# Optimization experiments

Measured on AMD Instinct MI355X. Metric: run time of the kernel, lower is better.

The kernel has to match this reference:

```python
"""Hybrid chunk-causal streaming-encoder trunk: 4 layers of parallel head groups.

Each layer is one sub-layer with a single mixer:
  x <- x + g(c) * W_out( concat[ FoX(h) * silu(gate_fox), MLA(h) * silu(gate_mla) ] )
  h  = RMSNorm(x) * (1 + scale(c)) + shift(c)
The FoX group holds 8 forgetting-attention heads and the MLA group holds 8
multi-head latent attention heads. One combined input projection feeds both groups
and one output projection merges them. A final RMSNorm closes the trunk.

Inputs:
  x         (BATCH, SEQ, D_MODEL) float32   residual stream
  c         (BATCH, D_MODEL)      float32   per-sequence conditioning vector
  positions (BATCH, SEQ)          int32     absolute frame positions (stream offset + index)
  per-layer parameters stacked on a leading DEPTH axis, plus final_g (D_MODEL,)
Output:
  (BATCH, SEQ, D_MODEL)
"""
import jax, jax.numpy as jnp
from jax import lax
import numpy as np

D_MODEL = 1024
BATCH = 8
SEQ = 4096
DEPTH = 4

CHUNK = 64
Q_BLOCK = 128

D_MIX = D_MODEL
FOX_HEADS = 8
FOX_HEAD_DIM = 64
FOX_W = FOX_HEADS * FOX_HEAD_DIM
MLA_HEADS = 8
MLA_NOPE = 64
MLA_ROPE = 32
MLA_V = 64
MLA_W = MLA_HEADS * MLA_V
Q_LORA = 256
KV_LORA = 128
ROPE_THETA = 10000.0
EPS = 1e-6

IN_SIZES = (FOX_W, FOX_W, FOX_W, FOX_HEADS, FOX_W,
            Q_LORA, KV_LORA, MLA_ROPE, MLA_W)
N_IN = FOX_W * 4 + FOX_HEADS + Q_LORA + KV_LORA + MLA_ROPE + MLA_W


def rms_norm(x, g):
    xf = x.astype(jnp.float32)
    y = xf * lax.rsqrt(jnp.mean(xf * xf, axis=-1, keepdims=True) + EPS) * g.astype(jnp.float32)
    return y.astype(x.dtype)


def to_blocks(a):
    b, s = a.shape[0], a.shape[1]
    return a.reshape((b, s // Q_BLOCK, Q_BLOCK) + a.shape[2:]).swapaxes(0, 1)


def from_blocks(a):
    nb, b, qb = a.shape[0], a.shape[1], a.shape[2]
    return a.swapaxes(0, 1).reshape((b, nb * qb) + a.shape[3:])


def apply_rope(t, cos, sin):
    tf = t.astype(jnp.float32)
    t1, t2 = jnp.split(tf, 2, axis=-1)
    out = jnp.concatenate([t1 * cos - t2 * sin, t2 * cos + t1 * sin], axis=-1)
    return out.astype(t.dtype)


def fox_attention(q, k, v, log_f):
    """Forgetting attention. q,k,v (B,S,H,Dh); log_f (B,S,H) float32.
    logit[t,s] = q_t.k_s / sqrt(Dh) + sum_{s<j<=t} log f_j, for s <= t (per-frame causal)."""
    s_len = q.shape[1]
    cum = jnp.cumsum(log_f, axis=1)
    cum_k = cum.transpose(0, 2, 1)
    key_idx = jnp.arange(s_len)
    scale = FOX_HEAD_DIM ** -0.5

    def block(args):
        qb, cum_qb, start = args
        s = jnp.einsum('bqhd,bkhd->bhqk', qb, k, preferred_element_type=jnp.float32) * scale
        s = s + cum_qb.transpose(0, 2, 1)[..., None] - cum_k[:, :, None, :]
        q_idx = start + jnp.arange(Q_BLOCK)
        mask = key_idx[None, :] <= q_idx[:, None]
        p = jax.nn.softmax(jnp.where(mask, s, -jnp.inf), axis=-1)
        return jnp.einsum('bhqk,bkhd->bqhd', p.astype(v.dtype), v)

    starts = jnp.arange(s_len // Q_BLOCK, dtype=jnp.int32) * Q_BLOCK
    out = lax.map(block, (to_blocks(q), to_blocks(cum), starts))
    return from_blocks(out)


def mla_attention(q_nope, q_rope, k_nope, k_rope, v):
    """Latent attention with decoupled rotary key, block-causal over CHUNK-sized chunks.
    q_nope/k_nope (B,S,H,NOPE); q_rope (B,S,H,ROPE); k_rope (B,S,ROPE) shared; v (B,S,H,V)."""
    s_len = q_nope.shape[1]
    key_chunk = jnp.arange(s_len) // CHUNK
    scale = (MLA_NOPE + MLA_ROPE) ** -0.5

    def block(args):
        qn, qr, start = args
        s = jnp.einsum('bqhd,bkhd->bhqk', qn, k_nope, preferred_element_type=jnp.float32)
        s = s + jnp.einsum('bqhr,bkr->bhqk', qr, k_rope, preferred_element_type=jnp.float32)
        q_chunk = (start + jnp.arange(Q_BLOCK)) // CHUNK
        mask = key_chunk[None, :] <= q_chunk[:, None]
        p = jax.nn.softmax(jnp.where(mask, s * scale, -jnp.inf), axis=-1)
        return jnp.einsum('bhqk,bkhd->bqhd', p.astype(v.dtype), v)

    starts = jnp.arange(s_len // Q_BLOCK, dtype=jnp.int32) * Q_BLOCK
    out = lax.map(block, (to_blocks(q_nope), to_blocks(q_rope), starts))
    return from_blocks(out)


def setup_inputs(seed: int = 0) -> dict:
    key = jax.random.key(seed)
    ks = jax.random.split(key, 16)
    f32 = jnp.float32
    x = jax.random.normal(ks[0], (BATCH, SEQ, D_MODEL), f32)
    c = jax.random.normal(ks[1], (BATCH, D_MODEL), f32)
    offset = jax.random.randint(ks[2], (BATCH,), 0, 16, dtype=jnp.int32) * CHUNK
    positions = (offset[:, None] + jnp.arange(SEQ, dtype=jnp.int32)[None, :]).astype(jnp.int32)
    norm_g = 1.0 + 0.02 * jax.random.normal(ks[3], (DEPTH, D_MODEL), f32)
    w_ada = 0.5 * jax.random.normal(ks[4], (DEPTH, D_MODEL, 3 * D_MODEL), f32) * D_MODEL ** -0.5
    b_ada = 0.02 * jax.random.normal(ks[5], (DEPTH, 3 * D_MODEL), f32)
    w_in = jax.random.normal(ks[6], (DEPTH, D_MODEL, N_IN), f32) * D_MODEL ** -0.5
    b_f = jax.random.uniform(ks[7], (DEPTH, FOX_HEADS), f32, 1.0, 4.0)
    q_norm_g = 1.0 + 0.02 * jax.random.normal(ks[8], (DEPTH, Q_LORA), f32)
    w_uq = jax.random.normal(ks[9], (DEPTH, Q_LORA, MLA_HEADS * (MLA_NOPE + MLA_ROPE)), f32) * Q_LORA ** -0.5
    kv_norm_g = 1.0 + 0.02 * jax.random.normal(ks[10], (DEPTH, KV_LORA), f32)
    w_ukv = jax.random.normal(ks[11], (DEPTH, KV_LORA, MLA_HEADS * (MLA_NOPE + MLA_V)), f32) * KV_LORA ** -0.5
    w_out = jax.random.normal(ks[12], (DEPTH, D_MIX, D_MODEL), f32) * D_MIX ** -0.5
    final_g = 1.0 + 0.02 * jax.random.normal(ks[13], (D_MODEL,), f32)
    return {"x": x, "c": c, "positions": positions, "norm_g": norm_g, "w_ada": w_ada,
            "b_ada": b_ada, "w_in": w_in, "b_f": b_f, "q_norm_g": q_norm_g, "w_uq": w_uq,
            "kv_norm_g": kv_norm_g, "w_ukv": w_ukv, "w_out": w_out, "final_g": final_g}


def reference(x, c, positions, norm_g, w_ada, b_ada, w_in, b_f, q_norm_g, w_uq,
              kv_norm_g, w_ukv, w_out, final_g):
    b, s_len, _ = x.shape
    splits = [int(i) for i in np.cumsum(IN_SIZES)[:-1]]

    inv_freq = 1.0 / (ROPE_THETA ** (jnp.arange(0, MLA_ROPE, 2, dtype=jnp.float32) / MLA_ROPE))
    ang = positions.astype(jnp.float32)[..., None] * inv_freq
    cos, sin = jnp.cos(ang), jnp.sin(ang)

    c_act = jax.nn.silu(c)
    for l in range(DEPTH):
        mod = c_act @ w_ada[l] + b_ada[l]
        shift, scale, gate = jnp.split(mod, 3, axis=-1)
        h = rms_norm(x, norm_g[l]) * (1.0 + scale[:, None, :]) + shift[:, None, :]

        z = h @ w_in[l]
        fq, fk, fv, ff, fg, q_lat, kv_lat, k_r, mg = jnp.split(z, splits, axis=-1)

        log_f = jax.nn.log_sigmoid(ff.astype(jnp.float32) + b_f[l].astype(jnp.float32))
        y_fox = fox_attention(fq.reshape(b, s_len, FOX_HEADS, FOX_HEAD_DIM),
                              fk.reshape(b, s_len, FOX_HEADS, FOX_HEAD_DIM),
                              fv.reshape(b, s_len, FOX_HEADS, FOX_HEAD_DIM), log_f)
        y_fox = y_fox.reshape(b, s_len, FOX_W) * jax.nn.silu(fg)

        q = (rms_norm(q_lat, q_norm_g[l]) @ w_uq[l]).reshape(b, s_len, MLA_HEADS, MLA_NOPE + MLA_ROPE)
        q_nope, q_rope = q[..., :MLA_NOPE], q[..., MLA_NOPE:]
        q_rope = apply_rope(q_rope, cos[:, :, None, :], sin[:, :, None, :])
        kv = (rms_norm(kv_lat, kv_norm_g[l]) @ w_ukv[l]).reshape(b, s_len, MLA_HEADS, MLA_NOPE + MLA_V)
        k_nope, v = kv[..., :MLA_NOPE], kv[..., MLA_NOPE:]
        k_rope = apply_rope(k_r, cos, sin)
        y_mla = mla_attention(q_nope, q_rope, k_nope, k_rope, v)
        y_mla = y_mla.reshape(b, s_len, MLA_W) * jax.nn.silu(mg)

        y = jnp.concatenate([y_fox, y_mla], axis=-1) @ w_out[l]
        x = x + gate[:, None, :] * y

    return rms_norm(x, final_g)
```

## Files before the change

kernel.hip:

```cpp
#include <hip/hip_runtime.h>
#include <hip/hip_cooperative_groups.h>
#include <cstdio>
#include <cstdint>
#include <cmath>
namespace cg = cooperative_groups;
__device__ __forceinline__ int otid(int wave_s) { int l; asm volatile("v_mbcnt_lo_u32_b32 %0, -1, 0\n\tv_mbcnt_hi_u32_b32 %0, -1, %0" : "=v"(l)); int w = wave_s; asm volatile("" : "+s"(w)); return (w << 6) | l; }
namespace pg8 {
#define PG8_LAS __attribute__((address_space(3)))
typedef unsigned short bf16_t;
typedef short bf16x8 __attribute__((ext_vector_type(8)));
typedef float f32x4 __attribute__((ext_vector_type(4)));
typedef unsigned u32x4 __attribute__((ext_vector_type(4)));
constexpr int BM = 256, BK = 64, HALF = 128, HTB = HALF * BK * 2  , STAGE_BYTES = 8 * HTB, NXCD = 8, WGM = 8;

__host__ __device__ __forceinline__ int lds_byte(int r, int c) { const int st = (r >> 4) * 2 + (c >> 5), rr = r & 15, cc = c & 31, ob = rr * 64 + cc * 2; return st * 1024 + (ob ^ (((ob >> 9) & 1) << 5)); }
__host__ __device__ __forceinline__ void stage_rc(int b, int& R, int& C) { const int st = b / 1024, sb = b % 1024, swz = sb ^ (((sb >> 9) & 1) << 5); R = (st >> 1) * 16 + swz / 64; C = (st & 1) * 32 + (swz % 64) / 2; }
__host__ __device__ __forceinline__ int perm32(int rho) { const int n = rho >> 4, i = rho & 15; return 8 * (i >> 2) + 4 * n + (i & 3); }

struct Unit { int pm, pn; };
struct Gemm { const bf16_t* A; const bf16_t* Bt; int M, N, K; };

struct StaticOrder {
    int nM, nN, nwg, G, c;
    __host__ __device__ void init(int M, int N, int G_, int c_) { nM = M / BM; nN = N / BM; nwg = nM * nN; G = G_; c = c_; }
// ... 68 lines not shown
            const char* a1 = cA + (size_t)(t + 1) * kstep;
            const char* a2 = last ? nA : cA + (size_t)(t + 2) * kstep; const char* b2 = last ? nB : cB + (size_t)(t + 2) * kstep;
            const char* a3 = a2 + kstep; const char* b3 = b2 + kstep;
            if (last && has_next) S.a_ready(nxt);
            if constexpr (SP2) {
            PG8_LDB(B0, 0, 0); PG8_LDB(B1, 0, 1); PG8_SCHED; PG8_LDA(At, 0, 0); PG8_STAGE(PG8_SA(1, 1), a1 + hstep, voffA);
            PG8_WAIT_V(8); PG8_WAIT_L(0); PG8_BAR; PG8_MMA(0, 0, At, B0); PG8_MMA(0, 1, At, B1); PG8_BAR; PG8_SCHED;
            PG8_LDA(At, 0, 1); PG8_STAGE(PG8_SB(0, 0), b2, voffB); PG8_STAGE(PG8_SB(0, 1), b2 + hstep, voffB); PG8_STAGE(PG8_SA(0, 0), a2, voffA);
            PG8_WAIT_V(8); PG8_WAIT_L(0); PG8_BAR; PG8_MMA(1, 0, At, B0); PG8_MMA(1, 1, At, B1); PG8_BAR; PG8_SCHED;
            PG8_LDB(B0, 1, 0); PG8_LDB(B1, 1, 1); PG8_SCHED; PG8_LDA(At, 1, 0); PG8_STAGE(PG8_SA(0, 1), a2 + hstep, voffA);
            PG8_WAIT_V(8); PG8_WAIT_L(0); PG8_BAR; PG8_MMA(0, 0, At, B0); PG8_MMA(0, 1, At, B1); PG8_BAR; PG8_SCHED;
            PG8_LDA(At, 1, 1); PG8_STAGE(PG8_SB(1, 0), b3, voffB); PG8_STAGE(PG8_SB(1, 1), b3 + hstep, voffB); PG8_STAGE(PG8_SA(1, 0), a3, voffA);
            PG8_WAIT_V(8); PG8_WAIT_L(0); PG8_BAR; PG8_MMA(1, 0, At, B0); PG8_MMA(1, 1, At, B1); PG8_BAR; PG8_SCHED;
            } else {
            PG8_LDB(B0, 0, 0); PG8_SCHED; PG8_LDA(At, 0, 0); PG8_STAGE(PG8_SA(1, 1), a1 + hstep, voffA);
            PG8_WAIT_L(8); PG8_BAR; PG8_WAIT_L(0); PG8_MMA(0, 0, At, B0); PG8_BAR; PG8_SCHED;
            PG8_LDB(B1, 0, 1); PG8_STAGE(PG8_SB(0, 0), b2, voffB);
            PG8_BAR; PG8_WAIT_L(0); PG8_MMA(0, 1, At, B1); PG8_BAR;
            PG8_LDA(At, 0, 1); PG8_STAGE(PG8_SA(0, 0), a2, voffA);
            PG8_BAR; PG8_WAIT_L(0); PG8_MMA(1, 0, At, B0); PG8_BAR; PG8_SCHED;
            PG8_STAGE(PG8_SB(0, 1), b2 + hstep, voffB);
            PG8_WAIT_V(6); PG8_BAR; PG8_MMA(1, 1, At, B1); PG8_BAR;
            PG8_LDB(B0, 1, 0); PG8_SCHED; PG8_LDA(At, 1, 0); PG8_STAGE(PG8_SA(0, 1), a2 + hstep, voffA);
            PG8_WAIT_L(8); PG8_BAR; PG8_WAIT_L(0); PG8_MMA(0, 0, At, B0); PG8_BAR; PG8_SCHED;
            PG8_LDB(B1, 1, 1); PG8_STAGE(PG8_SB(1, 0), b3, voffB);
            PG8_BAR; PG8_WAIT_L(0); PG8_MMA(0, 1, At, B1); PG8_BAR;
            PG8_LDA(At, 1, 1); PG8_STAGE(PG8_SA(1, 0), a3, voffA);
            PG8_BAR; PG8_WAIT_L(0); PG8_MMA(1, 0, At, B0); PG8_BAR; PG8_SCHED;
            PG8_STAGE(PG8_SB(1, 1), b3 + hstep, voffB);
            PG8_WAIT_V(6); PG8_BAR; PG8_MMA(1, 1, At, B1); PG8_BAR;
            }
        }
        if constexpr (ALIGN_EPI) { if (wr == 0) PG8_BAR; }
        if constexpr (!Epi::AFTER_DRAIN) { int fr2 = fr, fq2 = fq; asm volatile("" : "+v"(fr2), "+v"(fq2)); E(acc, cur, wr, wc, fr2, fq2); S.done(cur); }
        if (!has_next) break;
#pragma unroll
        for (int a = 0; a < 2; ++a)
#pragma unroll
            for (int b = 0; b < 2; ++b)
#pragma unroll
                for (int m = 0; m < 4; ++m)
#pragma unroll
                    for (int n = 0; n < 2; ++n) acc[a][b][m][n] = (f32x4){0.f, 0.f, 0.f, 0.f};
        cur = nxt; cA = nA; cB = nB; ++ui;
        if constexpr (ALIGN_EPI) { if (wr == 1) PG8_BAR; }
    }
    PG8_WAIT_V(0);
    if constexpr (!ALIGN_EPI) { if (wr == 0) PG8_BAR; }
    PG8_BAR;
    if constexpr (Epi::AFTER_DRAIN) { E.fused(acc, cur, wr, wc, fr, fq, lds, wid, lane); S.done(cur); }
#undef PG8_SA
#undef PG8_SB
#undef PG8_STAGE
#undef PG8_LDA
#undef PG8_LDB
#undef PG8_MMA
#undef PG8_WAIT_V
#undef PG8_WAIT_L
#undef PG8_BAR
#undef PG8_SCHED
}
}

#define LAS __attribute__((address_space(3)))
typedef unsigned short bf16_t;
typedef short bf16x8 __attribute__((ext_vector_type(8)));
typedef float f32x4 __attribute__((ext_vector_type(4)));
typedef float f32x16 __attribute__((ext_vector_type(16)));
typedef unsigned u32x4 __attribute__((ext_vector_type(4)));
typedef unsigned u32x2 __attribute__((ext_vector_type(2)));
typedef short v4i16_t __attribute__((ext_vector_type(4)));

constexpr int NB = 8, SEQ = 4096, DM = 1024, DEPTH = 4, MTOK = NB * SEQ, NIN = 2984, NINP = 3072;
constexpr float EPS_ = 1e-6f, LOG2E = 1.4426950408889634f;
constexpr float C2F = 0.125f * LOG2E;
constexpr float C2M = 0.10206207261596575f * LOG2E;
constexpr int LDS_BYTES = 132096;

constexpr size_t MiB = 1u << 20;
constexpr size_t WS_WIN = 2 * MiB, WS_WOUT = 26 * MiB, WS_WUQ = 34 * MiB, WS_WUKV = 36 * MiB, WS_MOD = 37 * MiB, WS_COS = 38 * MiB, WS_SIN = 40 * MiB,
                 WS_LOGF = 42 * MiB, WS_CUM = 43 * MiB, WS_SSQQ = 44 * MiB, WS_SSQK = 45 * MiB, WS_H = 48 * MiB, WS_QF = 112 * MiB, WS_KF = 144 * MiB,
                 WS_VF = 176 * MiB, WS_GATE = 208 * MiB, WS_QLAT = 272 * MiB, WS_KVLAT = 288 * MiB, WS_KR = 296 * MiB, WS_QM = 298 * MiB, WS_KM = 346 * MiB,
                 WS_VM = 378 * MiB, WS_END = 410 * MiB;

__device__ __forceinline__ unsigned f2bf(float f) { unsigned u = __builtin_bit_cast(unsigned, f); return (u + 0x7fffu + ((u >> 16) & 1u)) >> 16; }
typedef float f32x2_t __attribute__((ext_vector_type(2))); typedef __bf16 bf16x2_t __attribute__((ext_vector_type(2)));
__device__ __forceinline__ unsigned cvtpk_s(float lo, float hi) { f32x2_t v = {lo, hi}; bf16x2_t b = __builtin_convertvector(v, bf16x2_t); return __builtin_bit_cast(unsigned, b); }
__device__ __forceinline__ unsigned pk2(float lo, float hi) { return cvtpk_s(lo, hi); }
__device__ __forceinline__ float bf2f(bf16_t v) { return __builtin_bit_cast(float, (unsigned)v << 16); }
__device__ __forceinline__ u32x2 pk4(f32x4 v) { u32x2 w; w.x = pk2(v[0], v[1]); w.y = pk2(v[2], v[3]); return w; }
__device__ __forceinline__ float silu_f(float v) { return v * __builtin_amdgcn_rcpf(1.f + __builtin_amdgcn_exp2f(-1.4426950408889634f * v)); }
__device__ __forceinline__ f32x4 silu4(f32x4 v) { return (f32x4){silu_f(v[0]), silu_f(v[1]), silu_f(v[2]), silu_f(v[3])}; }
__device__ __forceinline__ float logsig_f(float x) { return fminf(x, 0.f) - log1pf(expf(-fabsf(x))); }
__device__ __forceinline__ float shx(float v, int mask, int lane) { return __builtin_bit_cast(float, __builtin_amdgcn_ds_bpermute((lane ^ mask) << 2, __builtin_bit_cast(int, v))); }
__device__ __forceinline__ float shup(float v, int off, int lane) { return __builtin_bit_cast(float, __builtin_amdgcn_ds_bpermute(((lane - off) & 63) << 2, __builtin_bit_cast(int, v))); }
__device__ __forceinline__ float wave_sum(float v, int lane) {
#pragma unroll
    for (int o = 1; o < 64; o <<= 1) v += shx(v, o, lane);
    return v;
}
#define LDS_WAIT() asm volatile("s_waitcnt lgkmcnt(0)" ::: "memory")


#define XB_TMO      128
#define XB_XCNT(j)  (256  + 64 * (j))
#define XB_XSUB(j)  (1280 + 64 * (j))
#define XB_XGEN(j)  (2304 + 64 * (j))
#define XB_TOP      3328
#define XB_TOPGEN   3392
#define XCD_BAR_WORDS 3456
#define XB_SPIN_CAP (1u << 18)
__device__ __forceinline__ unsigned xb_ld(unsigned* p)              { return __hip_atomic_load(p, __ATOMIC_RELAXED, __HIP_MEMORY_SCOPE_AGENT); }
__device__ __forceinline__ unsigned xb_add(unsigned* p, unsigned v) { return __hip_atomic_fetch_add(p, v, __ATOMIC_RELAXED, __HIP_MEMORY_SCOPE_AGENT); }
__device__ __forceinline__ unsigned xb_xcc_id() { return (unsigned)__builtin_amdgcn_s_getreg((3 << 11) | 20) & 0xFu; }
#define XB_SPIN(cond, bar) do { unsigned _sp = 0; while (cond) { __builtin_amdgcn_s_sleep(1); \
    if ((++_sp & 255u) == 0u) { if (xb_ld(&(bar)[XB_TMO])) break; if (_sp > XB_SPIN_CAP) { atomicAdd(&(bar)[XB_TMO], 1u); break; } } } } while (0)
__device__ __forceinline__ void xcd_barrier_complete(unsigned* bar, unsigned x, unsigned& nloc, unsigned& nx) {
    const unsigned G = gridDim.x * gridDim.y * gridDim.z;
    unsigned sum, cnt, mine, sp = 0u;
    for (;;) {
        sum = 0u; cnt = 0u; mine = 0u;
#pragma unroll
        for (unsigned j = 0; j < 16; ++j) { const unsigned c = xb_ld(&bar[XB_XCNT(j)]); sum += c; cnt += (c > 0u) ? 1u : 0u; mine = (j == x) ? c : mine; }
        if (sum == G) break;
        __builtin_amdgcn_s_sleep(1);
        if ((++sp & 255u) == 0u) { if (xb_ld(&bar[XB_TMO])) break; if (sp > XB_SPIN_CAP) { atomicAdd(&bar[XB_TMO], 1u); break; } }
    }
    nloc = mine > 0u ? mine : 1u; nx = cnt > 0u ? cnt : 1u;
}
__device__ __forceinline__ void xcd_barrier(unsigned* bar, volatile LAS unsigned* st, int tid) {
    asm volatile("s_waitcnt vmcnt(0)" ::: "memory");
    __syncthreads();
    if (tid == 0) {
        const unsigned x = xb_xcc_id();
        __builtin_amdgcn_s_waitcnt(0);
        unsigned nloc = st[0], nx = st[1];
        if (nloc == 0u) { xcd_barrier_complete(bar, x, nloc, nx); st[0] = nloc; st[1] = nx; }
        const unsigned old = xb_add(&bar[XB_XSUB(x)], 1u);
        const unsigned gen = old / nloc;
        if (old + 1u == (gen + 1u) * nloc) {
            __builtin_amdgcn_fence(__ATOMIC_RELEASE, "agent");
            asm volatile("s_waitcnt vmcnt(0)" ::: "memory");
            const unsigned og = xb_add(&bar[XB_TOP], 1u);
            const unsigned tg = og / nx;
            if (og + 1u == (tg + 1u) * nx) xb_add(&bar[XB_TOPGEN], 1u);
            else XB_SPIN(xb_ld(&bar[XB_TOPGEN]) == tg, bar);
            __builtin_amdgcn_fence(__ATOMIC_ACQUIRE, "agent");
            xb_add(&bar[XB_XGEN(x)], 1u);
            asm volatile("s_waitcnt vmcnt(0)" ::: "memory");
        } else {
            XB_SPIN(xb_ld(&bar[XB_XGEN(x)]) == gen, bar);
            __builtin_amdgcn_fence(__ATOMIC_ACQUIRE, "agent");
            asm volatile("s_waitcnt vmcnt(0)" ::: "memory");
        }
    }
    __syncthreads();
}

using pg8::Unit;
struct EpiIn {
    static constexpr bool PERM = false, AFTER_DRAIN = false;
    unsigned char* ws; const float* BF;
    __device__ __forceinline__ void operator()(const f32x4 (&acc)[2][2][4][2], const Unit& u, int wr, int wc, int fr, int fq) const {
        const int row0 = u.pm * 256 + wr * 64 + fr;
        bf16_t* QF = (bf16_t*)(ws + WS_QF); bf16_t* GATE = (bf16_t*)(ws + WS_GATE); bf16_t* QLAT = (bf16_t*)(ws + WS_QLAT); bf16_t* KVLAT = (bf16_t*)(ws + WS_KVLAT); bf16_t* KR = (bf16_t*)(ws + WS_KR);
        float* LOGF = (float*)(ws + WS_LOGF); float* SSQQ = (float*)(ws + WS_SSQQ); float* SSQK = (float*)(ws + WS_SSQK); const float* COS = (const float*)(ws + WS_COS); const float* SIN = (const float*)(ws + WS_SIN);
// ... 88 lines not shown
        float rs[2][4];
#pragma unroll
        for (int ai = 0; ai < 2; ++ai)
#pragma unroll
            for (int m = 0; m < 4; ++m) { const f32x4 s = *(const f32x4*)(SSQ + (size_t)(row0 + ai * 128 + m * 16) * 4); rs[ai][m] = rsqrtf(((s[0] + s[1]) + (s[2] + s[3])) * (1.f / 256.f) + EPS_) * C2M; }
#pragma unroll
        for (int bj = 0; bj < 2; ++bj) {
            const int gcol = u.pn * 256 + bj * 128 + wc * 32; const bool rope = ((gcol >> 5) % 3) == 2;
#pragma unroll
            for (int ai = 0; ai < 2; ++ai)
#pragma unroll
                for (int m = 0; m < 4; ++m) { const size_t row = (size_t)(row0 + ai * 128 + m * 16);
                    f32x4 v0 = acc[ai][bj][m][0] * rs[ai][m], v1 = acc[ai][bj][m][1] * rs[ai][m];
                    if (rope) { const f32x4 cs = *(const f32x4*)(COS + row * 16 + 4 * fq), sn = *(const f32x4*)(SIN + row * 16 + 4 * fq);
                        const f32x4 o1 = v0 * cs - v1 * sn, o2 = v1 * cs + v0 * sn; v0 = o1; v1 = o2; }
                    bf16_t* rp = QM + row * 768 + gcol + 4 * fq; *(u32x2*)(rp) = pk4(v0); *(u32x2*)(rp + 16) = pk4(v1); if (m & 1) asm volatile("" ::: "memory"); }
        }
    }
};
struct EpiKV {
    static constexpr bool PERM = false, AFTER_DRAIN = false;
    unsigned char* ws;
    __device__ __forceinline__ void operator()(const f32x4 (&acc)[2][2][4][2], const Unit& u, int wr, int wc, int fr, int fq) const {
        const int row0 = u.pm * 256 + wr * 64 + fr;
        const float* SSQ = (const float*)(ws + WS_SSQK); bf16_t* KM = (bf16_t*)(ws + WS_KM);
        float rs[2][4];
#pragma unroll
        for (int ai = 0; ai < 2; ++ai)
#pragma unroll
            for (int m = 0; m < 4; ++m) { const f32x4 s = *(const f32x4*)(SSQ + (size_t)(row0 + ai * 128 + m * 16) * 4); rs[ai][m] = rsqrtf(((s[0] + s[1]) + (s[2] + s[3])) * (1.f / 128.f) + EPS_); }
#pragma unroll
        for (int bj = 0; bj < 2; ++bj) {
            const int gcol = u.pn * 256 + bj * 128 + wc * 32; const int head = gcol >> 7, within = gcol & 127;
            bf16_t* base = KM + (within < 64 ? (size_t)0 : (size_t)((WS_VM - WS_KM) / 2)); const int c0 = head * 64 + (within & 63) + 4 * fq;
#pragma unroll
            for (int ai = 0; ai < 2; ++ai)
#pragma unroll
                for (int m = 0; m < 4; ++m) { bf16_t* rp = base + (size_t)(row0 + ai * 128 + m * 16) * 512 + c0;
#pragma unroll
                    for (int n = 0; n < 2; ++n) *(u32x2*)(rp + 16 * n) = pk4(acc[ai][bj][m][n] * rs[ai][m]); }
        }
    }
};
struct EpiOut {
    static constexpr bool PERM = false, AFTER_DRAIN = false;
    const float* XIN; float* XOUT; const float* MODG;
    __device__ __forceinline__ void operator()(const f32x4 (&acc)[2][2][4][2], const Unit& u, int wr, int wc, int fr, int fq) const {
        const int row0 = u.pm * 256 + wr * 64 + fr; const int b = (u.pm * 256) >> 12;
#pragma unroll
        for (int bj = 0; bj < 2; ++bj) {
            const int col = u.pn * 256 + bj * 128 + wc * 32 + 4 * fq;
            const f32x4 g0 = *(const f32x4*)(MODG + (size_t)b * 3072 + col), g1 = *(const f32x4*)(MODG + (size_t)b * 3072 + col + 16);
            f32x4 xi[2][4][2];
#pragma unroll
            for (int ai = 0; ai < 2; ++ai)
#pragma unroll
                for (int m = 0; m < 4; ++m) { const size_t off = (size_t)(row0 + ai * 128 + m * 16) * 1024 + col; xi[ai][m][0] = *(const f32x4*)(XIN + off); xi[ai][m][1] = *(const f32x4*)(XIN + off + 16); }
#pragma unroll
            for (int ai = 0; ai < 2; ++ai)
#pragma unroll
                for (int m = 0; m < 4; ++m) { const size_t off = (size_t)(row0 + ai * 128 + m * 16) * 1024 + col;
                    *(f32x4*)(XOUT + off) = xi[ai][m][0] + g0 * acc[ai][bj][m][0]; *(f32x4*)(XOUT + off + 16) = xi[ai][m][1] + g1 * acc[ai][bj][m][1]; }
            asm volatile("" ::: "memory");
        }
    }
};

__device__ __forceinline__ int crow(int r, int hi) { return (r & 3) + 8 * (r >> 2) + 4 * hi; }
__device__ __forceinline__ bf16x8 vtr2(const LAS unsigned char* p) {
    const v4i16_t lo = __builtin_amdgcn_ds_read_tr16_b64_v4i16((LAS v4i16_t*)p), hi = __builtin_amdgcn_ds_read_tr16_b64_v4i16((LAS v4i16_t*)(p + 512));
    return (bf16x8){lo[0], lo[1], lo[2], lo[3], hi[0], hi[1], hi[2], hi[3]};
}
constexpr int AT_KBUF = 13312, AT_OFF_V = 2 * AT_KBUF, AT_OFF_CK = AT_OFF_V + 2 * 8192, AT_OFF_WS = AT_OFF_CK + 512;

template <bool MLA>
__device__ __forceinline__ void attn_unit(LAS unsigned char* lds, int b, int h, int qb, unsigned char* ws, int wave_s) {
    constexpr int DQK = MLA ? 96 : 64, NDS = DQK / 16, KROW = MLA ? 208 : 144, QP = MLA ? 768 : 512;
    const bf16_t* Q = (const bf16_t*)(ws + (MLA ? WS_QM : WS_QF)); const bf16_t* K = (const bf16_t*)(ws + (MLA ? WS_KM : WS_KF)); const bf16_t* V = (const bf16_t*)(ws + (MLA ? WS_VM : WS_VF));
    const bf16_t* KRp = (const bf16_t*)(ws + WS_KR); const float* CUM = (const float*)(ws + WS_CUM); const bf16_t* GATE = (const bf16_t*)(ws + WS_GATE); bf16_t* Y = (bf16_t*)(ws + WS_H);
    const int tid = otid(wave_s), lane = tid & 63, r32 = lane & 31, hi = lane >> 5; const int wid = __builtin_amdgcn_readfirstlane(tid >> 6);
    const int par = 0;
    const int q0 = qb * 256, qw0 = q0 + wid * 32; const size_t rowbase = (size_t)b * SEQ;
    const int NT = q0 / 64 + 4;
    bf16x8 qr[NDS];
    { const bf16_t* qp = Q + (rowbase + qw0 + r32) * QP + h * DQK + hi * 8;
#pragma unroll
      for (int ds = 0; ds < NDS; ++ds) qr[ds] = *(const bf16x8*)(qp + ds * 16); }
    const int krow = tid >> 3, kch = tid & 7;
    const bf16_t* kgu = K + rowbase * 512 + h * 64; const unsigned koff = (unsigned)(krow * 512 + kch * 8); const int kdst = krow * KROW + kch * 16;
    const bf16_t* krgu = KRp + rowbase * 32; const unsigned kroff = (unsigned)((tid >> 2) * 32 + (tid & 3) * 8); const int krdst = (tid >> 2) * KROW + 128 + (tid & 3) * 16;
    const int vdh = tid >> 8, vrow = (tid >> 2) & 63, vc4 = tid & 3;
    const bf16_t* vgu = V + rowbase * 512 + h * 64; const unsigned voff = (unsigned)(vrow * 512 + vdh * 32 + vc4 * 8); const int vdst = AT_OFF_V + vdh * 4096 + vrow * 64 + vc4 * 16;
    const float* ckgu = CUM + (size_t)(b * 8 + h) * SEQ; const unsigned ckoff = (unsigned)(tid & 63);
    u32x4 kreg, krreg = (u32x4){0u, 0u, 0u, 0u}, vreg; float ckreg = 0.f;
#define AT_LOADK(t) do { kreg = *(const u32x4*)(kgu + (size_t)(t) * 64 * 512 + koff); \
        if (MLA) { if (tid < 256) krreg = *(const u32x4*)(krgu + (size_t)(t) * 64 * 32 + kroff); } else { if (tid < 64) ckreg = -ckgu[(size_t)(t) * 64 + ckoff]; } } while (0)
#define AT_STOREK(bf) do { *(LAS u32x4*)(lds + (bf) * AT_KBUF + kdst) = kreg; \
        if (MLA) { if (tid < 256) *(LAS u32x4*)(lds + (bf) * AT_KBUF + krdst) = krreg; } else { if (tid < 64) *(LAS float*)(lds + AT_OFF_CK + (bf) * 256 + tid * 4) = ckreg; } } while (0)
#define AT_LOADV(t) do { vreg = *(const u32x4*)(vgu + (size_t)(t) * 64 * 512 + voff); } while (0)
#define AT_STOREV(bf) do { *(LAS u32x4*)(lds + (bf) * 8192 + vdst) = vreg; } while (0)
    float mhat = -1e30f, lsum = 0.f; f32x16 o0 = {}, o1 = {};
    const int vb = AT_OFF_V + ((lane >> 4) & 1) * 32 + (lane & 3) * 8 + (4 * hi + ((lane & 15) >> 2)) * 64;
#define AT_QK(P0, P1, t_, MASKOK) do { const int bf_ = (t_) & 1; \
        if (!MLA) { _Pragma("unroll") for (int g = 0; g < 4; ++g) { const f32x4 c0 = *(const LAS f32x4*)(lds + AT_OFF_CK + bf_ * 256 + (8 * g + 4 * hi) * 4), c1 = *(const LAS f32x4*)(lds + AT_OFF_CK + bf_ * 256 + (32 + 8 * g + 4 * hi) * 4); \
                _Pragma("unroll") for (int e = 0; e < 4; ++e) { P0[4 * g + e] = c0[e]; P1[4 * g + e] = c1[e]; } } } \
        else { P0 = (f32x16){}; P1 = (f32x16){}; } \
        const LAS unsigned char* kb_ = lds + bf_ * AT_KBUF + r32 * KROW + hi * 16; \
        _Pragma("unroll") for (int ds = 0; ds < NDS; ++ds) { \
            const bf16x8 kf0 = *(const LAS bf16x8*)(kb_ + ds * 32), kf1 = *(const LAS bf16x8*)(kb_ + 32 * KROW + ds * 32); \
            P0 = __builtin_amdgcn_mfma_f32_32x32x16_bf16(kf0, qr[ds], P0, 0, 0, 0); \
            P1 = __builtin_amdgcn_mfma_f32_32x32x16_bf16(kf1, qr[ds], P1, 0, 0, 0); } \
        if (MASKOK && !MLA && (t_) * 64 + 63 > qw0) { const int q_ = qw0 + r32; \
            _Pragma("unroll") for (int r = 0; r < 16; ++r) { const int kv = (t_) * 64 + crow(r, hi); if (kv > q_) P0[r] = -INFINITY; if (kv + 32 > q_) P1[r] = -INFINITY; } } } while (0)
#define AT_QKF(P0, P1, t_, MASKOK) do { const int bf_ = (t_) & 1; \
        if (!MLA) { _Pragma("unroll") for (int g = 0; g < 4; ++g) { const f32x4 c0 = *(const LAS f32x4*)(lds + AT_OFF_CK + bf_ * 256 + (8 * g + 4 * hi) * 4), c1 = *(const LAS f32x4*)(lds + AT_OFF_CK + bf_ * 256 + (32 + 8 * g + 4 * hi) * 4); \
                _Pragma("unroll") for (int e = 0; e < 4; ++e) { P0[4 * g + e] = c0[e]; P1[4 * g + e] = c1[e]; } } } \
        else { P0 = (f32x16){}; P1 = (f32x16){}; } \
        const LAS unsigned char* kb_ = lds + bf_ * AT_KBUF + r32 * KROW + hi * 16; \
        _Pragma("unroll") for (int hb = 0; hb < 2; ++hb) { bf16x8 kf_[NDS]; \
            _Pragma("unroll") for (int d2 = 0; d2 < NDS / 2; ++d2) { const int ds = hb * (NDS / 2) + d2; kf_[2 * d2] = *(const LAS bf16x8*)(kb_ + ds * 32); kf_[2 * d2 + 1] = *(const LAS bf16x8*)(kb_ + 32 * KROW + ds * 32); } \
            __builtin_amdgcn_sched_barrier(0); \
            _Pragma("unroll") for (int d2 = 0; d2 < NDS / 2; ++d2) { const int ds = hb * (NDS / 2) + d2; \
                P0 = __builtin_amdgcn_mfma_f32_32x32x16_bf16(kf_[2 * d2], qr[ds], P0, 0, 0, 0); \
                P1 = __builtin_amdgcn_mfma_f32_32x32x16_bf16(kf_[2 * d2 + 1], qr[ds], P1, 0, 0, 0); } } \
        if (MASKOK && !MLA && (t_) * 64 + 63 > qw0) { const int q_ = qw0 + r32; \
            _Pragma("unroll") for (int r = 0; r < 16; ++r) { const int kv = (t_) * 64 + crow(r, hi); if (kv > q_) P0[r] = -INFINITY; if (kv + 32 > q_) P1[r] = -INFINITY; } } } while (0)
#define AT_SMPV(P0, P1, t_) do { const int bf_ = (t_) & 1; \
        float ra = fmaxf(fmaxf(P0[0], P0[1]), P1[0]), rb = fmaxf(fmaxf(P0[2], P0[3]), P1[1]); ra = fmaxf(fmaxf(ra, P1[2]), P1[3]); \
        _Pragma("unroll") for (int r = 4; r < 16; r += 4) { ra = fmaxf(fmaxf(ra, P0[r]), P0[r + 1]); rb = fmaxf(fmaxf(rb, P0[r + 2]), P0[r + 3]); ra = fmaxf(fmaxf(ra, P1[r]), P1[r + 1]); rb = fmaxf(fmaxf(rb, P1[r + 2]), P1[r + 3]); } \
        float rm = fmaxf(ra, rb); { auto rr = __builtin_amdgcn_permlane32_swap(__float_as_uint(rm), __float_as_uint(rm), false, false); rm = fmaxf(__uint_as_float(rr[0]), __uint_as_float(rr[1])); } \
        if (__any(rm > mhat + 16.f)) { \
            const float mnew = fmaxf(mhat, rm), alpha = __builtin_amdgcn_exp2f(mhat - mnew); \
            lsum *= alpha; mhat = mnew; \
            _Pragma("unroll") for (int r = 0; r < 16; ++r) { o0[r] *= alpha; o1[r] *= alpha; } } \
        float sacc = 0.f; \
        _Pragma("unroll") for (int r = 0; r < 16; ++r) { P0[r] = __builtin_amdgcn_exp2f(P0[r] - mhat); P1[r] = __builtin_amdgcn_exp2f(P1[r] - mhat); sacc += P0[r] + P1[r]; } \
        lsum += sacc; \
        u32x4 pw[4]; \
        _Pragma("unroll") for (int s = 0; s < 2; ++s) { \
            pw[s]     = (u32x4){cvtpk_s(P0[8 * s], P0[8 * s + 1]), cvtpk_s(P0[8 * s + 2], P0[8 * s + 3]), cvtpk_s(P0[8 * s + 4], P0[8 * s + 5]), cvtpk_s(P0[8 * s + 6], P0[8 * s + 7])}; \
            pw[2 + s] = (u32x4){cvtpk_s(P1[8 * s], P1[8 * s + 1]), cvtpk_s(P1[8 * s + 2], P1[8 * s + 3]), cvtpk_s(P1[8 * s + 4], P1[8 * s + 5]), cvtpk_s(P1[8 * s + 6], P1[8 * s + 7])}; } \
        const LAS unsigned char* vp_ = lds + vb + bf_ * 8192; \
        _Pragma("unroll") for (int s = 0; s < 4; ++s) { \
            const bf16x8 pa = __builtin_bit_cast(bf16x8, pw[s]); \
            const bf16x8 v0 = vtr2(vp_ + s * 1024), v1 = vtr2(vp_ + 4096 + s * 1024); \
            o0 = __builtin_amdgcn_mfma_f32_32x32x16_bf16(v0, pa, o0, 0, 0, 0); \
            o1 = __builtin_amdgcn_mfma_f32_32x32x16_bf16(v1, pa, o1, 0, 0, 0); } } while (0)
#define AT_STEP(PAR, C0, C1, N0, N1, t_) do { \
        if ((t_) + 2 < NT) AT_LOADK((t_) + 2); if ((t_) + 1 < NT) AT_LOADV((t_) + 1); \
        const bool actN_ = ((t_) + 1 < NT) && (((t_) + 1) * 64 <= qw0), actC_ = ((t_) * 64 <= qw0); \
        __builtin_amdgcn_sched_barrier(0); \
        if (PAR == 0) { if (actN_) AT_QK(N0, N1, (t_) + 1, true); if (actC_) AT_SMPV(C0, C1, t_); } \
        else          { if (actC_) AT_SMPV(C0, C1, t_); if (actN_) AT_QK(N0, N1, (t_) + 1, true); } \
        __builtin_amdgcn_sched_barrier(0); \
        if ((t_) + 2 < NT) AT_STOREK((t_) & 1); if ((t_) + 1 < NT) AT_STOREV(((t_) + 1) & 1); \
        __syncthreads(); } while (0)
#define AT_STEADY(PAR, C0, C1, N0, N1, t_) do { \
        AT_LOADK((t_) + 2); AT_LOADV((t_) + 1); \
        __builtin_amdgcn_sched_barrier(0); \
        if (PAR == 0) { AT_QKF(N0, N1, (t_) + 1, false); AT_SMPV(C0, C1, t_); } \
        else          { AT_SMPV(C0, C1, t_); AT_QK(N0, N1, (t_) + 1, false); \
            _Pragma("unroll") for (int i_ = 0; i_ < 2 * NDS; ++i_) { __builtin_amdgcn_sched_group_barrier(0x002, 12, 0); __builtin_amdgcn_sched_group_barrier(0x008, 1, 0); } } \
        __builtin_amdgcn_sched_barrier(0); \
        AT_STOREK((t_) & 1); AT_STOREV(((t_) + 1) & 1); \
        __syncthreads(); } while (0)
    f32x16 sa0, sa1, sb0, sb1;
    __syncthreads();
    AT_LOADK(0); AT_LOADV(0); AT_STOREK(0); AT_STOREV(0); AT_LOADK(1); AT_STOREK(1);
    __syncthreads();
    AT_QK(sa0, sa1, 0, true);
    __syncthreads();
    int t = 0;
    if (par == 0) {
        for (; t + 6 < NT; t += 2) { AT_STEADY(0, sa0, sa1, sb0, sb1, t); AT_STEADY(0, sb0, sb1, sa0, sa1, t + 1); }
        for (; t < NT; t += 2) { AT_STEP(0, sa0, sa1, sb0, sb1, t); AT_STEP(0, sb0, sb1, sa0, sa1, t + 1); }
    } else {
        for (; t + 6 < NT; t += 2) { AT_STEADY(1, sa0, sa1, sb0, sb1, t); AT_STEADY(1, sb0, sb1, sa0, sa1, t + 1); }
        for (; t < NT; t += 2) { AT_STEP(1, sa0, sa1, sb0, sb1, t); AT_STEP(1, sb0, sb1, sa0, sa1, t + 1); }
    }
#undef AT_LOADK
#undef AT_STOREK
#undef AT_LOADV
#undef AT_STOREV
#undef AT_QK
#undef AT_QKF
#undef AT_SMPV
#undef AT_STEP
#undef AT_STEADY
    float lt; { auto rr = __builtin_amdgcn_permlane32_swap(__float_as_uint(lsum), __float_as_uint(lsum), false, false); lt = __uint_as_float(rr[0]) + __uint_as_float(rr[1]); }
    const float rl = __builtin_amdgcn_rcpf(lt);
    const size_t ob = (rowbase + qw0 + r32) * 1024 + (MLA ? 512 : 0) + h * 64 + 4 * hi;
#pragma unroll
    for (int g = 0; g < 4; ++g) {
        const u32x2 ga = *(const u32x2*)(GATE + ob + 8 * g), gb = *(const u32x2*)(GATE + ob + 32 + 8 * g);
        f32x4 a = (f32x4){o0[4 * g], o0[4 * g + 1], o0[4 * g + 2], o0[4 * g + 3]} * rl, c = (f32x4){o1[4 * g], o1[4 * g + 1], o1[4 * g + 2], o1[4 * g + 3]} * rl;
        a = a * (f32x4){__builtin_bit_cast(float, ga.x << 16), __builtin_bit_cast(float, ga.x & 0xffff0000u), __builtin_bit_cast(float, ga.y << 16), __builtin_bit_cast(float, ga.y & 0xffff0000u)};
        c = c * (f32x4){__builtin_bit_cast(float, gb.x << 16), __builtin_bit_cast(float, gb.x & 0xffff0000u), __builtin_bit_cast(float, gb.y << 16), __builtin_bit_cast(float, gb.y & 0xffff0000u)};
        *(u32x2*)(Y + ob + 8 * g) = pk4(a); *(u32x2*)(Y + ob + 32 + 8 * g) = pk4(c);
    }
}

template <int MODE>
__device__ __forceinline__ void transpose_item(const float* __restrict__ W, int K, int Nsrc, int Ndst, bf16_t* __restrict__ WT, const float* __restrict__ kscale, LAS float* scr, int item, int lane) {
    const int nblk = Ndst / 32, kb = item / nblk, nb = item % nblk, k0 = 64 * kb, n0 = 32 * nb;
    const int nd = n0 + (lane & 31); int ns = nd; bool valid = true;
    if (MODE == 1) { if (nd < 1536) ns = nd; else if (nd < 2976) ns = nd + 8; else if (nd < 2984) ns = nd - 1440; else { ns = 0; valid = false; } }
#pragma unroll 32
    for (int i = 0; i < 32; ++i) { const int kk = 2 * i + (lane >> 5); float v = valid ? W[(size_t)(k0 + kk) * Nsrc + ns] : 0.f; if (kscale) v *= kscale[k0 + kk]; scr[kk * 33 + (lane & 31)] = v; }
    LDS_WAIT();
    const int c = lane & 7;
#pragma unroll
    for (int j = 0; j < 4; ++j) { const int n = (lane >> 3) + 8 * j; const LAS float* s = scr + (8 * c) * 33 + n;
        u32x4 o; o.x = pk2(s[0 * 33], s[1 * 33]); o.y = pk2(s[2 * 33], s[3 * 33]); o.z = pk2(s[4 * 33], s[5 * 33]); o.w = pk2(s[6 * 33], s[7 * 33]);
        *(u32x4*)(WT + (size_t)(n0 + n) * K + k0 + 8 * c) = o; }
    LDS_WAIT();
}

struct Args { const void* in[14]; float* out; unsigned char* ws; };

__global__ void __launch_bounds__(512) mk_fwd(Args args) {
    extern __shared__ __attribute__((aligned(16))) unsigned char smem[];
    LAS unsigned char* lds = (LAS unsigned char*)smem;
    cg::grid_group grid = cg::this_grid();
    const int wave_s = __builtin_amdgcn_readfirstlane((int)threadIdx.x >> 6);
    const int G = gridDim.x, bx = blockIdx.x, NGW = G * 8;
    unsigned char* ws = args.ws; float* X = args.out;
    float* MOD = (float*)(ws + WS_MOD);
    unsigned* bar = (unsigned*)ws;
    volatile LAS unsigned* bst = (volatile LAS unsigned*)(lds + 131072);
    { const int t0 = otid(wave_s); if (t0 < 2) bst[t0] = 0u; __syncthreads(); if (t0 == 0) (void)xb_add(&bar[XB_XCNT(xb_xcc_id())], 1u); }
#define GRID_BAR() xcd_barrier(bar, bst, otid(wave_s))

    {
        const int tid = otid(wave_s), lane = tid & 63; const int wave = __builtin_amdgcn_readfirstlane(tid >> 6); const int gw = bx * 8 + wave;
        const float* c_in = (const float*)args.in[1]; const int* pos_in = (const int*)args.in[2];
        const float* w_ada = (const float*)args.in[4]; const float* b_ada = (const float*)args.in[5];
        const float* w_in = (const float*)args.in[6]; const float* q_norm_g = (const float*)args.in[8];
        const float* w_uq = (const float*)args.in[9]; const float* kv_norm_g = (const float*)args.in[10]; const float* w_ukv = (const float*)args.in[11];
        const float* w_out = (const float*)args.in[12];
        bf16_t* WIN = (bf16_t*)(ws + WS_WIN); bf16_t* WOUT = (bf16_t*)(ws + WS_WOUT); bf16_t* WUQ = (bf16_t*)(ws + WS_WUQ); bf16_t* WUKV = (bf16_t*)(ws + WS_WUKV);
        float* COS = (float*)(ws + WS_COS); float* SIN = (float*)(ws + WS_SIN);
        for (int unit = bx; unit < DEPTH * 48; unit += G) {
            LAS float* cact = (LAS float*)lds; LAS float* red = (LAS float*)(lds + 32768);
            const int l = unit / 48, n = (unit % 48) * 64 + lane;
            for (int i = tid; i < NB * DM; i += 512) cact[i] = silu_f(c_in[i]);
            __syncthreads();
            float a[8];
#pragma unroll
            for (int b = 0; b < 8; ++b) a[b] = 0.f;
            const float* wp = w_ada + ((size_t)l * DM + 128 * wave) * 3072 + n;
#pragma unroll 16
            for (int kk = 0; kk < 128; ++kk) { const float wv = wp[(size_t)kk * 3072];
#pragma unroll
                for (int b = 0; b < 8; ++b) a[b] += cact[b * DM + 128 * wave + kk] * wv; }
#pragma unroll
            for (int b = 0; b < 8; ++b) red[(wave * 8 + b) * 64 + lane] = a[b];
            __syncthreads();
            { float s = b_ada[l * 3072 + n];
#pragma unroll
              for (int w2 = 0; w2 < 8; ++w2) s += red[(w2 * 8 + wave) * 64 + lane];
              MOD[(size_t)(l * 8 + wave) * 3072 + n] = s; }
            __syncthreads();
        }
        { LAS float* scr = (LAS float*)(lds + 49152) + wave * (64 * 33);
          constexpr int I_IN = 16 * 96, I_OUT = 16 * 32, I_UQ = 4 * 24, I_UKV = 2 * 32, I_L = I_IN + I_OUT + I_UQ + I_UKV;
          for (int it = gw; it < DEPTH * I_L; it += NGW) {
              const int l = it / I_L; int r = it % I_L;
              if (r < I_IN) { transpose_item<1>(w_in + (size_t)l * DM * NIN, DM, NIN, NINP, WIN + (size_t)l * NINP * DM, nullptr, scr, r, lane); continue; } r -= I_IN;
              if (r < I_OUT) { transpose_item<0>(w_out + (size_t)l * DM * DM, DM, DM, DM, WOUT + (size_t)l * DM * DM, nullptr, scr, r, lane); continue; } r -= I_OUT;
              if (r < I_UQ) { transpose_item<0>(w_uq + (size_t)l * 256 * 768, 256, 768, 768, WUQ + (size_t)l * 768 * 256, q_norm_g + l * 256, scr, r, lane); continue; } r -= I_UQ;
              transpose_item<0>(w_ukv + (size_t)l * 128 * 1024, 128, 1024, 1024, WUKV + (size_t)l * 1024 * 128, kv_norm_g + l * 128, scr, r, lane);
          } }
        for (int idx = bx * 512 + tid; idx < MTOK * 16; idx += G * 512) {
            const int tok = idx >> 4, i = idx & 15;
            const float inv = 1.0f / powf(10000.0f, (float)(2 * i) * (1.0f / 32.0f));
            const float ang = (float)pos_in[tok] * inv; float sn, cs; sincosf(ang, &sn, &cs);
            COS[idx] = cs; SIN[idx] = sn;
        }
    }

    grid.sync();
    for (int l = 0; l <= DEPTH; ++l) {
        if (l > 0) GRID_BAR();
        {
            const int tid = otid(wave_s), lane = tid & 63; const int wave = __builtin_amdgcn_readfirstlane(tid >> 6); const int gw = bx * 8 + wave;
            const bool fin = (l == DEPTH);
            const float* xs = (l == 0) ? (const float*)args.in[0] : X; const float* gsrc = fin ? (const float*)args.in[13] : (const float*)args.in[3] + l * DM;
            bf16_t* H = (bf16_t*)(ws + WS_H);
            for (int r0 = gw * 16; r0 < MTOK; r0 += NGW * 16) {
                const int b = r0 >> 12;
                f32x4 gs[4], sh[4];
#pragma unroll
                for (int j = 0; j < 4; ++j) { const int col = 4 * lane + 256 * j; const f32x4 g = *(const f32x4*)(gsrc + col);
                    if (fin) { gs[j] = g; sh[j] = (f32x4){0.f, 0.f, 0.f, 0.f}; }
                    else { const f32x4 sc = *(const f32x4*)(MOD + (size_t)(l * 8 + b) * 3072 + 1024 + col); gs[j] = g * (sc + 1.0f); sh[j] = *(const f32x4*)(MOD + (size_t)(l * 8 + b) * 3072 + col); } }
                for (int rr = 0; rr < 16; ++rr) {
                    const size_t row = (size_t)(r0 + rr);
                    f32x4 v[4]; float ss = 0.f;
#pragma unroll
                    for (int j = 0; j < 4; ++j) { v[j] = *(const f32x4*)(xs + row * DM + 4 * lane + 256 * j); ss += (v[j][0] * v[j][0] + v[j][1] * v[j][1]) + (v[j][2] * v[j][2] + v[j][3] * v[j][3]); }
                    const float rstd = rsqrtf(wave_sum(ss, lane) * (1.f / DM) + EPS_);
                    if (fin) {
#pragma unroll
                        for (int j = 0; j < 4; ++j) *(f32x4*)(X + row * DM + 4 * lane + 256 * j) = v[j] * rstd * gs[j];
                    } else {
#pragma unroll
                        for (int j = 0; j < 4; ++j) *(u32x2*)(H + row * DM + 4 * lane + 256 * j) = pk4(v[j] * rstd * gs[j] + sh[j]);
                    }
                }
            }
        }
        if (l == DEPTH) break;
        GRID_BAR();
        {
            pg8::Gemm g{(const bf16_t*)(ws + WS_H), (const bf16_t*)(ws + WS_WIN) + (size_t)l * NINP * DM, MTOK, NINP, DM}; pg8::StaticOrder S; S.init(MTOK, NINP, G, bx);
            EpiIn E{ws, (const float*)args.in[7] + l * 8};
            pg8::gemm_phase<EpiIn, pg8::StaticOrder, true, true>(lds, g, S, E, wave_s);
        }
        GRID_BAR();
        {
            const int tid = otid(wave_s), lane = tid & 63; const int wave = __builtin_amdgcn_readfirstlane(tid >> 6);
            const float* LOGF = (const float*)(ws + WS_LOGF); float* CUM = (float*)(ws + WS_CUM);
            for (int u = bx; u < 64; u += G) {
                LAS float* wsum = (LAS float*)lds;
                const float* lf = LOGF + (size_t)(u >> 3) * SEQ * 8 + (u & 7);
                float v[8]; float s = 0.f;
#pragma unroll
                for (int i = 0; i < 8; ++i) { s += lf[(size_t)(8 * tid + i) * 8]; v[i] = s; }
                float incl = s;
#pragma unroll
                for (int off = 1; off < 64; off <<= 1) { const float t = shup(incl, off, lane); if (lane >= off) incl += t; }
                if (lane == 63) wsum[wave] = incl;
                __syncthreads();
                float base = 0.f;
                for (int w2 = 0; w2 < wave; ++w2) base += wsum[w2];
                const float excl = base + incl - s;
#pragma unroll
                for (int i = 0; i < 8; ++i) CUM[(size_t)u * SEQ + 8 * tid + i] = (excl + v[i]) * LOG2E;
                __syncthreads();
            }
        }
        { pg8::Gemm g{(const bf16_t*)(ws + WS_QLAT), (const bf16_t*)(ws + WS_WUQ) + (size_t)l * 768 * 256, MTOK, 768, 256}; pg8::StaticOrder S; S.init(MTOK, 768, G, bx);
          EpiQ E{ws};
          pg8::gemm_phase<EpiQ, pg8::StaticOrder, true, true>(lds, g, S, E, wave_s); }
        __syncthreads();
        { pg8::Gemm g{(const bf16_t*)(ws + WS_KVLAT), (const bf16_t*)(ws + WS_WUKV) + (size_t)l * 1024 * 128, MTOK, 1024, 128}; pg8::StaticOrder S; S.init(MTOK, 1024, G, bx);
          EpiKV E{ws};
          pg8::gemm_phase<EpiKV, pg8::StaticOrder, true, true>(lds, g, S, E, wave_s); }
        GRID_BAR();
        {
            const int vcu = (G % 8 == 0) ? (bx % 8) * (G / 8) + bx / 8 : bx;
            for (int u = vcu; u < 2048; u += G) {
                const int i = u & 255, j = u >> 8; const int bh = i >> 2, s = i & 3, jj = j & 3;
                const int qb = (jj == 0) ? 15 - s : (jj == 1) ? 8 + s : (jj == 2) ? 7 - s : s;
                if (j < 4) attn_unit<true>(lds, bh >> 3, bh & 7, qb, ws, wave_s);
                else attn_unit<false>(lds, bh >> 3, bh & 7, qb, ws, wave_s);
            }
        }
        GRID_BAR();
        {
            pg8::Gemm g{(const bf16_t*)(ws + WS_H), (const bf16_t*)(ws + WS_WOUT) + (size_t)l * DM * DM, MTOK, DM, DM}; pg8::StaticOrder S; S.init(MTOK, DM, G, bx);
            EpiOut E{l == 0 ? (const float*)args.in[0] : X, X, MOD + (size_t)l * 8 * 3072 + 2048};
            pg8::gemm_phase<EpiOut, pg8::StaticOrder, true, true>(lds, g, S, E, wave_s);
        }
    }
}

extern "C" void kernel_launch(void* const* d_in, const int* in_sizes, int n_in, void* d_out, int out_size, void* d_ws, size_t ws_size, hipStream_t stream) {
    static int grid = 0;
    if (grid == 0) {
        if (n_in != 14 || out_size != MTOK * DM || ws_size < WS_END) { fprintf(stderr, "kernel_launch: unexpected shapes (n_in %d, out %d, ws %zu)\n", n_in, out_size, ws_size); grid = -1; return; }
        int dev = 0, cus = 0, per_cu = 0;
        (void)hipGetDevice(&dev); (void)hipDeviceGetAttribute(&cus, hipDeviceAttributeMultiprocessorCount, dev);
        (void)hipFuncSetAttribute((const void*)mk_fwd, hipFuncAttributeMaxDynamicSharedMemorySize, LDS_BYTES);
        if (hipOccupancyMaxActiveBlocksPerMultiprocessor(&per_cu, (const void*)mk_fwd, 512, LDS_BYTES) != hipSuccess || per_cu < 1) per_cu = 1;
        (void)hipGetLastError();
        grid = cus * per_cu;
    }
    if (grid < 0) return;
    (void)hipMemsetAsync(d_ws, 0, 16384, stream);
    Args a{};
    for (int i = 0; i < 14; ++i) a.in[i] = d_in[i];
    a.out = (float*)d_out; a.ws = (unsigned char*)d_ws;
    void* kargs[] = {&a};
    hipError_t e = hipLaunchCooperativeKernel((const void*)mk_fwd, dim3(grid), dim3(512), kargs, LDS_BYTES, stream);
    if (e != hipSuccess) fprintf(stderr, "cooperative launch failed: %s (grid %d)\n", hipGetErrorString(e), grid);
}
```

Before: 3.924 ms.

## Skip negligible FoX key tiles via decay bound and schedule attention dynamically

Computes per-(batch,head) maxima of squared q/k norms with atomics, then bounds each key tile's logit as 2*|q||k| plus the cumulative log-forget decay. FoX attention starts from the first tile whose bound clears a fixed cutoff, so tiles the decay has driven to negligible weight are skipped. The static attention work split is replaced by an atomic work counter that hands out query blocks longest-first. This adds a norm-reduction pass and atomic traffic. The skip is a threshold approximation whose accuracy depends on how strongly the input gates decay, and the counter relies on the barrier region being zeroed per layer.

```diff
diff --git a/kernel.hip b/kernel.hip
--- a/kernel.hip
+++ b/kernel.hip
@@ -174,6 +174,8 @@
                  WS_LOGF = 42 * MiB, WS_CUM = 43 * MiB, WS_SSQQ = 44 * MiB, WS_SSQK = 45 * MiB, WS_H = 48 * MiB, WS_QF = 112 * MiB, WS_KF = 144 * MiB,
                  WS_VF = 176 * MiB, WS_GATE = 208 * MiB, WS_QLAT = 272 * MiB, WS_KVLAT = 288 * MiB, WS_KR = 296 * MiB, WS_QM = 298 * MiB, WS_KM = 346 * MiB,
                  WS_VM = 378 * MiB, WS_END = 410 * MiB;
+constexpr size_t WS_SB = 47 * MiB;
+constexpr int CTR_WORD = 3500;
 
 __device__ __forceinline__ unsigned f2bf(float f) { unsigned u = __builtin_bit_cast(unsigned, f); return (u + 0x7fffu + ((u >> 16) & 1u)) >> 16; }
 typedef float f32x2_t __attribute__((ext_vector_type(2))); typedef __bf16 bf16x2_t __attribute__((ext_vector_type(2)));
@@ -428,6 +430,22 @@
     const int par = 0;
     const int q0 = qb * 256, qw0 = q0 + wid * 32; const size_t rowbase = (size_t)b * SEQ;
     const int NT = q0 / 64 + 4;
+    int t0 = 0;
+    if (!MLA) {
+        LAS int* tb = (LAS int*)(lds + AT_OFF_WS);
+        if (wid == 0) {
+            const unsigned* SB = (const unsigned*)(ws + WS_SB) + (size_t)(b * 8 + h) * 2;
+            const float sb = sqrtf(__builtin_bit_cast(float, SB[0])) * sqrtf(__builtin_bit_cast(float, SB[1])) * 1.02f + 1.0f;
+            const float* cb_ = CUM + (size_t)(b * 8 + h) * SEQ; const float c0 = cb_[q0];
+            float Bd = -1e30f; if (lane < NT) Bd = 2.f * sb + c0 - cb_[64 * lane + 63];
+            const unsigned long long mk = __ballot(Bd >= -160.f);
+            int tmin = mk ? (int)__builtin_ctzll(mk) : 0;
+            tmin &= ~1; if (tmin > NT - 4) tmin = NT - 4;
+            if (lane == 0) *tb = tmin;
+        }
+        __syncthreads();
+        t0 = __builtin_amdgcn_readfirstlane(*tb);
+    }
     bf16x8 qr[NDS];
     { const bf16_t* qp = Q + (rowbase + qw0 + r32) * QP + h * DQK + hi * 8;
 #pragma unroll
@@ -512,11 +530,11 @@
         __syncthreads(); } while (0)
     f32x16 sa0, sa1, sb0, sb1;
     __syncthreads();
-    AT_LOADK(0); AT_LOADV(0); AT_STOREK(0); AT_STOREV(0); AT_LOADK(1); AT_STOREK(1);
+    AT_LOADK(t0); AT_LOADV(t0); AT_STOREK(0); AT_STOREV(0); AT_LOADK(t0 + 1); AT_STOREK(1);
     __syncthreads();
-    AT_QK(sa0, sa1, 0, true);
+    AT_QK(sa0, sa1, t0, true);
     __syncthreads();
-    int t = 0;
+    int t = t0;
     if (par == 0) {
         for (; t + 6 < NT; t += 2) { AT_STEADY(0, sa0, sa1, sb0, sb1, t); AT_STEADY(0, sb0, sb1, sa0, sa1, t + 1); }
         for (; t < NT; t += 2) { AT_STEP(0, sa0, sa1, sb0, sb1, t); AT_STEP(0, sb0, sb1, sa0, sa1, t + 1); }
@@ -659,6 +677,7 @@
         if (l == DEPTH) break;
         GRID_BAR();
         {
+            if (bx == 0) { const int t_ = otid(wave_s); if (t_ < 128) ((unsigned*)(ws + WS_SB))[t_] = 0u; }
             pg8::Gemm g{(const bf16_t*)(ws + WS_H), (const bf16_t*)(ws + WS_WIN) + (size_t)l * NINP * DM, MTOK, NINP, DM}; pg8::StaticOrder S; S.init(MTOK, NINP, G, bx);
             EpiIn E{ws, (const float*)args.in[7] + l * 8};
             pg8::gemm_phase<EpiIn, pg8::StaticOrder, true, true>(lds, g, S, E, wave_s);
@@ -667,6 +686,31 @@
         {
             const int tid = otid(wave_s), lane = tid & 63; const int wave = __builtin_amdgcn_readfirstlane(tid >> 6);
             const float* LOGF = (const float*)(ws + WS_LOGF); float* CUM = (float*)(ws + WS_CUM);
+            for (int u = bx; u < 256; u += G) {
+                const int bh = u >> 2, qt = u & 3; LAS float* red = (LAS float*)lds;
+                const size_t r0 = (size_t)(bh >> 3) * SEQ + qt * 1024 + 2 * tid;
+                float qm = 0.f, km = 0.f;
+#pragma unroll
+                for (int r = 0; r < 2; ++r) {
+                    const bf16_t* qp = (const bf16_t*)(ws + WS_QF) + (r0 + r) * 512 + (bh & 7) * 64; const bf16_t* kp = (const bf16_t*)(ws + WS_KF) + (r0 + r) * 512 + (bh & 7) * 64;
+                    float qs = 0.f, ks = 0.f;
+#pragma unroll
+                    for (int c = 0; c < 8; ++c) { const u32x4 a = *(const u32x4*)(qp + 8 * c), k4 = *(const u32x4*)(kp + 8 * c);
+#pragma unroll
+                        for (int e = 0; e < 4; ++e) { const float a0 = __builtin_bit_cast(float, a[e] << 16), a1 = __builtin_bit_cast(float, a[e] & 0xffff0000u), b0 = __builtin_bit_cast(float, k4[e] << 16), b1 = __builtin_bit_cast(float, k4[e] & 0xffff0000u);
+                            qs += a0 * a0 + a1 * a1; ks += b0 * b0 + b1 * b1; } }
+                    qm = fmaxf(qm, qs); km = fmaxf(km, ks);
+                }
+#pragma unroll
+                for (int o = 1; o < 64; o <<= 1) { qm = fmaxf(qm, shx(qm, o, lane)); km = fmaxf(km, shx(km, o, lane)); }
+                if (lane == 0) { red[2 * wave] = qm; red[2 * wave + 1] = km; }
+                __syncthreads();
+                if (tid == 0) { float a = 0.f, c = 0.f;
+                    for (int w2 = 0; w2 < 8; ++w2) { a = fmaxf(a, red[2 * w2]); c = fmaxf(c, red[2 * w2 + 1]); }
+                    unsigned* SB = (unsigned*)(ws + WS_SB) + (size_t)bh * 2;
+                    __hip_atomic_fetch_max(SB, __builtin_bit_cast(unsigned, a), __ATOMIC_RELAXED, __HIP_MEMORY_SCOPE_AGENT); __hip_atomic_fetch_max(SB + 1, __builtin_bit_cast(unsigned, c), __ATOMIC_RELAXED, __HIP_MEMORY_SCOPE_AGENT); }
+                __syncthreads();
+            }
             for (int u = bx; u < 64; u += G) {
                 LAS float* wsum = (LAS float*)lds;
                 const float* lf = LOGF + (size_t)(u >> 3) * SEQ * 8 + (u & 7);
@@ -695,11 +739,17 @@
           pg8::gemm_phase<EpiKV, pg8::StaticOrder, true, true>(lds, g, S, E, wave_s); }
         GRID_BAR();
         {
-            const int vcu = (G % 8 == 0) ? (bx % 8) * (G / 8) + bx / 8 : bx;
-            for (int u = vcu; u < 2048; u += G) {
-                const int i = u & 255, j = u >> 8; const int bh = i >> 2, s = i & 3, jj = j & 3;
-                const int qb = (jj == 0) ? 15 - s : (jj == 1) ? 8 + s : (jj == 2) ? 7 - s : s;
-                if (j < 4) attn_unit<true>(lds, bh >> 3, bh & 7, qb, ws, wave_s);
+            unsigned* ctr = bar + CTR_WORD + 64 * l;
+            LAS int* ub = (LAS int*)(lds + 131072 + 64);
+            for (;;) {
+                const int tq = otid(wave_s);
+                __syncthreads();
+                if (tq == 0) *ub = (int)__hip_atomic_fetch_add(ctr, 1u, __ATOMIC_RELAXED, __HIP_MEMORY_SCOPE_AGENT);
+                __syncthreads();
+                const int u = __builtin_amdgcn_readfirstlane(*ub);
+                if (u >= 2048) break;
+                const int r = u & 1023, qb = 15 - (r >> 6), bh = r & 63;
+                if (u < 1024) attn_unit<true>(lds, bh >> 3, bh & 7, qb, ws, wave_s);
                 else attn_unit<false>(lds, bh >> 3, bh & 7, qb, ws, wave_s);
             }
         }
```

Result: faster. 3.648 ms (-7.0%).
